# Optimization experiments

Hardware: AMD Instinct MI355X
Metric: run time of the kernel (lower is better)

The kernel has to match this reference:

```python
import math
import jax, jax.numpy as jnp
from jax import lax
import numpy as np

D_MODEL = 1024
BATCH = 8
SEQ = 2048
DEPTH = 2
DEC_BATCH = 128
DEC_SEQ = 1

H_A = 4
DK_A = 128
DV_A = 128
H_B = 4
DK_B = 128
DV_B = 128
CONV_W = 4
CHUNK_A = 64
CHUNK_B = 16
D_FF = -(-8 * D_MODEL // (3 * 256)) * 256
QK_A = H_A * DK_A
V_A = H_A * DV_A
K_B = H_B * DK_B
V_B = H_B * DV_B
CONV_DIM = 2 * QK_A + V_A
MIX_WIDTH = V_A + V_B
IN_SPLITS = (QK_A, QK_A, V_A, V_A, H_A, H_A, K_B, K_B, V_B, V_B)
IN_DIM = sum(IN_SPLITS)
EPS = 1e-6


def _rmsnorm(x, w):
    x32 = x.astype(jnp.float32)
    y = x32 * lax.rsqrt(jnp.mean(x32 * x32, axis=-1, keepdims=True) + EPS)
    return (y * w.astype(jnp.float32)).astype(x.dtype)


def _l2norm(x):
    return x * lax.rsqrt(jnp.sum(x * x, axis=-1, keepdims=True) + EPS)


def _pad_time(t, pad):
    if pad == 0:
        return t
    widths = [(0, 0)] * t.ndim
    widths[1] = (0, pad)
    return jnp.pad(t, widths)


def _to_chunks(t, C):
    Bn, Lp, H = t.shape[:3]
    t = t.reshape((Bn, Lp // C, C, H) + t.shape[3:])
    perm = (1, 0, 3, 2) + tuple(range(4, t.ndim))
    return jnp.transpose(t, perm)


def _from_chunks(o, L):
    n, Bn, H, C, V = o.shape
    return jnp.transpose(o, (1, 0, 3, 2, 4)).reshape(Bn, n * C, H, V)[:, :L]


def _causal_conv(u, buf, w):
    L = u.shape[1]
    full = jnp.concatenate([buf.astype(u.dtype), u], axis=1)
    out = full[:, 0:L] * w[0]
    for j in range(1, CONV_W):
        out = out + full[:, j:j + L] * w[j]
    return jax.nn.silu(out), full[:, full.shape[1] - (CONV_W - 1):]


def _gated_delta_chunked(q, k, v, g, beta, S0):
    Bn, L, H, DK = q.shape
    C = min(CHUNK_A, L)
    n = -(-L // C)
    pad = n * C - L
    q, k, v, g, beta = [_pad_time(t, pad) for t in (q, k, v, g, beta)]
    q = _to_chunks(q * DK ** -0.5, C)
    k = _to_chunks(k, C)
    v = _to_chunks(v, C)
    g = _to_chunks(g, C)
    beta = _to_chunks(beta, C)
    G = jnp.cumsum(g, axis=-1)
    eye = jnp.eye(C, dtype=jnp.float32)
    tril = jnp.tril(jnp.ones((C, C), dtype=bool))
    dec = jnp.exp(jnp.where(tril, G[..., :, None] - G[..., None, :], -jnp.inf))
    kb = k * beta[..., None]
    A = jnp.einsum('nbhik,nbhjk->nbhij', kb, k) * dec * (1.0 - eye)
    T = lax.linalg.triangular_solve(eye + A, jnp.broadcast_to(eye, A.shape), left_side=True, lower=True)
    u = jnp.einsum('nbhij,nbhjv->nbhiv', T, v * beta[..., None])
    w = jnp.einsum('nbhij,nbhjk->nbhik', T, kb * jnp.exp(G)[..., None])
    qk = jnp.einsum('nbhik,nbhjk->nbhij', q, k) * dec
    qd = q * jnp.exp(G)[..., None]
    kd = k * jnp.exp(G[..., -1:] - G)[..., None]
    gl = jnp.exp(G[..., -1])

    def step(S, xs):
        u_c, w_c, qk_c, qd_c, kd_c, gl_c = xs
        v_new = u_c - jnp.einsum('bhck,bhkv->bhcv', w_c, S)
        o = jnp.einsum('bhck,bhkv->bhcv', qd_c, S) + jnp.einsum('bhij,bhjv->bhiv', qk_c, v_new)
        S = S * gl_c[..., None, None] + jnp.einsum('bhck,bhcv->bhkv', kd_c, v_new)
        return S, o

    S, o = lax.scan(step, S0, (u, w, qk, qd, kd, gl))
    return _from_chunks(o, L), S


def _hgrn2_chunked(q, k, v, logf, S0):
    Bn, L, H, DK = q.shape
    C = min(CHUNK_B, L)
    n = -(-L // C)
    pad = n * C - L
    q, k, v, logf = [_to_chunks(_pad_time(t, pad), C) for t in (q, k, v, logf)]
    G = jnp.cumsum(logf, axis=-2)
    tril = jnp.tril(jnp.ones((C, C), dtype=bool))

    def step(S, xs):
        qc, kc, vc, Gc = xs
        diff = Gc[:, :, :, None, :] - Gc[:, :, None, :, :]
        dec = jnp.exp(jnp.where(tril[:, :, None], diff, -jnp.inf))
        A = jnp.sum(qc[:, :, :, None, :] * kc[:, :, None, :, :] * dec, axis=-1)
        o = jnp.einsum('bhik,bhkv->bhiv', qc * jnp.exp(Gc), S) + jnp.einsum('bhij,bhjv->bhiv', A, vc)
        Gl = Gc[:, :, -1:, :]
        S = S * jnp.exp(Gl[:, :, 0, :])[..., None] + jnp.einsum('bhck,bhcv->bhkv', kc * jnp.exp(Gl - Gc), vc)
        return S, o

    S, o = lax.scan(step, S0, (q, k, v, G))
    return _from_chunks(o, L), S


def _layer(x, c, S_a, buf, S_b, lb, w_ada, b_ada, norm1, w_in, conv_w, a_log, dt_bias,
           norm_a, norm_b, w_out, norm2, w_gate, w_up, w_down):
    f32 = jnp.float32
    Bn, L, _ = x.shape
    mods = (jax.nn.silu(c) @ w_ada + b_ada)[:, None, :]
    shift1, scale1, gate1, shift2, scale2, gate2 = jnp.split(mods, 6, axis=-1)
    h = _rmsnorm(x, norm1) * (1 + scale1) + shift1
    proj = h @ w_in
    cuts = np.cumsum(IN_SPLITS)[:-1].tolist()
    qa, ka, va, za, aa, ba, qb, fb, ib, ob = jnp.split(proj, cuts, axis=-1)
    qkv, new_buf = _causal_conv(jnp.concatenate([qa, ka, va], axis=-1), buf, conv_w)
    qkv = qkv.astype(f32)
    qa_, ka_, va_ = jnp.split(qkv, [QK_A, 2 * QK_A], axis=-1)
    qh = _l2norm(qa_.reshape(Bn, L, H_A, DK_A))
    kh = _l2norm(ka_.reshape(Bn, L, H_A, DK_A))
    vh = va_.reshape(Bn, L, H_A, DV_A)
    beta = jax.nn.sigmoid(ba.astype(f32))
    g = -jnp.exp(a_log.astype(f32)) * jax.nn.softplus(aa.astype(f32) + dt_bias.astype(f32))
    o_a, S_a_new = _gated_delta_chunked(qh, kh, vh, g, beta, S_a.astype(f32))
    o_a = _rmsnorm(o_a, norm_a) * jax.nn.silu(za.astype(f32).reshape(Bn, L, H_A, DV_A))
    lbh = lb.astype(f32).reshape(H_B, DK_B)
    f = lbh + (1.0 - lbh) * jax.nn.sigmoid(fb.astype(f32).reshape(Bn, L, H_B, DK_B))
    qbh = jax.nn.silu(qb.astype(f32).reshape(Bn, L, H_B, DK_B))
    ibh = ib.astype(f32).reshape(Bn, L, H_B, DV_B)
    o_b, S_b_new = _hgrn2_chunked(qbh, 1.0 - f, ibh, jnp.log(f), S_b.astype(f32))
    o_b = _rmsnorm(o_b, norm_b) * jax.nn.sigmoid(ob.astype(f32).reshape(Bn, L, H_B, DV_B))
    mix = jnp.concatenate([o_a.reshape(Bn, L, V_A), o_b.reshape(Bn, L, V_B)], axis=-1).astype(x.dtype) @ w_out
    x = x + gate1 * mix
    h = _rmsnorm(x, norm2) * (1 + scale2) + shift2
    x = x + gate2 * ((jax.nn.silu(h @ w_gate) * (h @ w_up)) @ w_down)
    return x, S_a_new, new_buf, S_b_new


def _trunk(x, c, S_a, buf, S_b, lb_all, stacked, norm_f):
    new_a, new_buf, new_b = [], [], []
    for l in range(DEPTH):
        x, sa, bf, sb = _layer(x, c, S_a[l], buf[l], S_b[l], lb_all[l], *[p[l] for p in stacked])
        new_a.append(sa)
        new_buf.append(bf)
        new_b.append(sb)
    return _rmsnorm(x, norm_f), jnp.stack(new_a), jnp.stack(new_buf), jnp.stack(new_b)


def setup_inputs(seed: int = 0) -> dict:
    key = jax.random.key(seed)
    ks = jax.random.split(key, 24)
    f32 = jnp.float32

    def nrm(k, shape, scale):
        return jax.random.normal(k, shape, f32) * scale

    dt = jnp.exp(jax.random.uniform(ks[13], (DEPTH, H_A), f32, math.log(1e-3), math.log(1e-1)))
    return {
        'x_prompt': nrm(ks[0], (BATCH, SEQ, D_MODEL), 1.0),
        'x_sample': nrm(ks[1], (DEC_BATCH, DEC_SEQ, D_MODEL), 1.0),
        'c_prompt': nrm(ks[2], (BATCH, D_MODEL), 1.0),
        'c_sample': nrm(ks[3], (DEC_BATCH, D_MODEL), 1.0),
        'state_delta': nrm(ks[4], (DEPTH, DEC_BATCH, H_A, DK_A, DV_A), 0.3),
        'state_conv': nrm(ks[5], (DEPTH, DEC_BATCH, CONV_W - 1, CONV_DIM), 1.0),
        'state_hgrn': nrm(ks[6], (DEPTH, DEC_BATCH, H_B, DK_B, DV_B), 0.5),
        'w_ada': nrm(ks[7], (DEPTH, D_MODEL, 6 * D_MODEL), 0.5 * D_MODEL ** -0.5),
        'b_ada': nrm(ks[8], (DEPTH, 6 * D_MODEL), 0.01),
        'norm1': 1.0 + nrm(ks[9], (DEPTH, D_MODEL), 0.01),
        'w_in': nrm(ks[10], (DEPTH, D_MODEL, IN_DIM), D_MODEL ** -0.5),
        'conv_w': nrm(ks[11], (DEPTH, CONV_W, CONV_DIM), CONV_W ** -0.5),
        'a_log': jnp.log(jax.random.uniform(ks[12], (DEPTH, H_A), f32, 1.0, 16.0)),
        'dt_bias': dt + jnp.log(-jnp.expm1(-dt)),
        'norm_a': 1.0 + nrm(ks[14], (DEPTH, DV_A), 0.01),
        'norm_b': 1.0 + nrm(ks[15], (DEPTH, DV_B), 0.01),
        'lb_logits': nrm(ks[16], (DEPTH, K_B), 1.0),
        'w_out': nrm(ks[17], (DEPTH, MIX_WIDTH, D_MODEL), MIX_WIDTH ** -0.5),
        'norm2': 1.0 + nrm(ks[18], (DEPTH, D_MODEL), 0.01),
        'w_gate': nrm(ks[19], (DEPTH, D_MODEL, D_FF), D_MODEL ** -0.5),
        'w_up': nrm(ks[20], (DEPTH, D_MODEL, D_FF), D_MODEL ** -0.5),
        'w_down': nrm(ks[21], (DEPTH, D_FF, D_MODEL), D_FF ** -0.5),
        'norm_f': 1.0 + nrm(ks[22], (D_MODEL,), 0.01),
    }


def reference(x_prompt, x_sample, c_prompt, c_sample, state_delta, state_conv, state_hgrn,
              w_ada, b_ada, norm1, w_in, conv_w, a_log, dt_bias, norm_a, norm_b, lb_logits,
              w_out, norm2, w_gate, w_up, w_down, norm_f):
    f32 = jnp.float32
    sm = jax.nn.softmax(lb_logits.astype(f32), axis=0)
    lb_all = jnp.cumsum(sm, axis=0) - sm[0:1]
    stacked = (w_ada, b_ada, norm1, w_in, conv_w, a_log, dt_bias, norm_a, norm_b,
               w_out, norm2, w_gate, w_up, w_down)
    bp = x_prompt.shape[0]
    sa0 = jnp.zeros((DEPTH, bp, H_A, DK_A, DV_A), f32)
    buf0 = jnp.zeros((DEPTH, bp, CONV_W - 1, CONV_DIM), x_prompt.dtype)
    sb0 = jnp.zeros((DEPTH, bp, H_B, DK_B, DV_B), f32)
    y_prompt, delta_p, conv_p, hgrn_p = _trunk(x_prompt, c_prompt, sa0, buf0, sb0, lb_all, stacked, norm_f)
    y_sample, delta_s, conv_s, hgrn_s = _trunk(x_sample, c_sample, state_delta, state_conv, state_hgrn,
                                               lb_all, stacked, norm_f)
    return (y_prompt, y_sample, delta_p, conv_p, hgrn_p, delta_s, conv_s, hgrn_s)
```

## Files before the change

kernel.hip:

```cpp
#include <hip/hip_runtime.h>
#include <hip/hip_cooperative_groups.h>
namespace cg = cooperative_groups;

#define LAS __attribute__((address_space(3)))
#define DI __device__ __forceinline__
typedef unsigned short bf16_t;
typedef short bf16x8 __attribute__((ext_vector_type(8)));
typedef short s16x4 __attribute__((ext_vector_type(4)));
typedef float f32x4 __attribute__((ext_vector_type(4)));
typedef float f32x2 __attribute__((ext_vector_type(2)));
typedef float f32x16 __attribute__((ext_vector_type(16)));
typedef unsigned u32x4 __attribute__((ext_vector_type(4)));
typedef unsigned u32x2 __attribute__((ext_vector_type(2)));
typedef __bf16 bf16x2_t __attribute__((ext_vector_type(2)));

constexpr int MP = 16384, MS = 128, MT = MP + MS, MPAD = 16640;
constexpr int DM = 1024, SEQ = 2048, NB = 8, NH = 4, DH = 128;
constexpr int INW = 4104, NIN = 4096, DFF = 2816, NGU = 5632, CONVD = 1536;
constexpr int NMOD = 6 * DM, MODROWS = NB + MS;
constexpr int NCH = 32, CH = 64;
constexpr float EPS = 1e-6f;
constexpr int PC_QA = 0, PC_KA = 512, PC_VA = 1024, PC_ZA = 1536, PC_QB = 2048, PC_FB = 2560, PC_IB = 3072, PC_OB = 3584;

constexpr size_t SZ_WIN = (size_t)NIN * DM * 2, SZ_WOUT = (size_t)DM * DM * 2, SZ_WGU = (size_t)NGU * DM * 2, SZ_WDN = (size_t)DM * DFF * 2;
// ... 464 lines not shown
    for (int q = 0; q < 3; ++q) { const int rowq = bid * 8 + wave + q * G * 8; if (rowq < MT) NORM_LOADROW(rowq, vn[q]); }
    for (int row = bid * 8 + wave; row < MT; row += G * 8) {
        const float* mr = mods + (size_t)modrow_of(row) * NMOD;
        f32x4 v[4]; float ss = 0.f;
#pragma unroll
        for (int j = 0; j < 4; ++j) { v[j] = vn[0][j]; vn[0][j] = vn[1][j]; vn[1][j] = vn[2][j]; }
        { const int nrow = row + 3 * G * 8; if (nrow < MT) NORM_LOADROW(nrow, vn[2]); }
#pragma unroll
        for (int j = 0; j < 4; ++j) ss += v[j].x * v[j].x + v[j].y * v[j].y + v[j].z * v[j].z + v[j].w * v[j].w;
        const float rs = rsqrtf(wave_sum(ss) * (1.f / DM) + EPS);
        float ab[8];
#pragma unroll
        for (int e = 0; e < 8; ++e) ab[e] = 0.f;
#pragma unroll
        for (int j = 0; j < 4; ++j) { const int col = 4 * (lane + 64 * j);
            const f32x4 w4 = *(const f32x4*)(nw + col), sc = *(const f32x4*)(mr + SCALE + col), sh = *(const f32x4*)(mr + SHIFT + col);
            f32x4 h = v[j] * rs * w4 * (sc + 1.f) + sh;
            u32x2 o; o.x = pk2(h.x, h.y); o.y = pk2(h.z, h.w);
            *(u32x2*)(H + (size_t)row * DM + col) = o;
            if (WHICH == 1) {
#pragma unroll
                for (int e = 0; e < 4; ++e) { const f32x4 a = *(const LAS f32x4*)(wab + (col + e) * 8), b = *(const LAS f32x4*)(wab + (col + e) * 8 + 4); const float hv = h[e];
                    ab[0] += hv * a.x; ab[1] += hv * a.y; ab[2] += hv * a.z; ab[3] += hv * a.w; ab[4] += hv * b.x; ab[5] += hv * b.y; ab[6] += hv * b.z; ab[7] += hv * b.w; }
            }
        }
        if (WHICH == 1) {
#pragma unroll
            for (int e = 0; e < 8; ++e) ab[e] = wave_sum(ab[e]);
            if (lane == 0) { *(f32x4*)(AB + (size_t)row * 8) = (f32x4){ab[0], ab[1], ab[2], ab[3]}; *(f32x4*)(AB + (size_t)row * 8 + 4) = (f32x4){ab[4], ab[5], ab[6], ab[7]}; }
        }
    }
}

constexpr int FIN_ROWS = 9;
DI void phase_final(const Params& P, const XcdBarrier& bar) {
    int tid_ = threadIdx.x; asm volatile("" : "+v"(tid_));
    const int tid = tid_, lane = tid & 63, wave = tid >> 6, G = gridDim.x, bid = blockIdx.x;
    const bf16_t* XB = (const bf16_t*)P.out; float* Y = P.out;
    u32x2 xr[FIN_ROWS][4];
#pragma unroll
    for (int k = 0; k < FIN_ROWS; ++k) { const int row = bid * 8 + wave + k * G * 8;
        if (row < MT) {
#pragma unroll
            for (int j = 0; j < 4; ++j) xr[k][j] = *(const u32x2*)(XB + (size_t)row * DM + 4 * (lane + 64 * j)); } }
    xcd_barrier(bar);
#pragma unroll
    for (int k = 0; k < FIN_ROWS; ++k) { const int row = bid * 8 + wave + k * G * 8;
        if (row < MT) {
            f32x4 v[4]; float ss = 0.f;
#pragma unroll
            for (int j = 0; j < 4; ++j) { v[j] = (f32x4){bflo(xr[k][j].x), bfhi(xr[k][j].x), bflo(xr[k][j].y), bfhi(xr[k][j].y)}; ss += v[j].x * v[j].x + v[j].y * v[j].y + v[j].z * v[j].z + v[j].w * v[j].w; }
            const float rs = rsqrtf(wave_sum(ss) * (1.f / DM) + EPS);
#pragma unroll
            for (int j = 0; j < 4; ++j) { const int col = 4 * (lane + 64 * j); const f32x4 w4 = *(const f32x4*)(P.norm_f + col); *(f32x4*)(Y + (size_t)row * DM + col) = v[j] * rs * w4; } } }
}
#define MFMA16(a, b, c) __builtin_amdgcn_mfma_f32_16x16x32_bf16((a), (b), (c), 0, 0, 0)
#define MFMA32(a, b, c) __builtin_amdgcn_mfma_f32_32x32x16_bf16((a), (b), (c), 0, 0, 0)
DI bf16x8 lds_frag16(const LAS unsigned char* p) { return *(const LAS bf16x8*)p; }

constexpr int CD_SCAL = 0;
constexpr int CD_A = 1024;
constexpr int CD_TB = CD_A + 64 * 272;
constexpr int CD_QN = CD_TB + 64 * 144;
constexpr int CD_KN = CD_QN + 64 * 272;
constexpr int CD_VBT = CD_KN + 64 * 272;
constexpr int CD_KBGT = CD_VBT + 128 * 144;
constexpr int CD_KDT = CD_KBGT + 128 * 144;
constexpr int CD_END = CD_KDT + 128 * 136;
static_assert(CD_END <= LDS_BYTES, "phase C delta LDS");
constexpr int CH_TOT = 0;
constexpr int CH_QH = 2048;
constexpr int CH_KH = CH_QH + 64 * 272;
constexpr int CH_KTT = CH_KH + 160 * 272;
constexpr int CH_VT = CH_KTT + 128 * 144;
constexpr int CH_AB = CH_VT + 128 * 144;
constexpr int CH_END = CH_AB + 64 * 144;
static_assert(CH_END <= LDS_BYTES, "phase C hgrn LDS");

struct DeltaIn { unsigned xr[3][11]; float aa, ba; };
DI void delta_load(const Params& P, int b, int h, int c, DeltaIn& in) {
    int tid_ = threadIdx.x; asm volatile("" : "+v"(tid_));
    const int lane = tid_ & 63, t0 = (tid_ >> 6) * 8;
    const bf16_t* PROJ = (const bf16_t*)(P.ws + WS_PROJ);
    const float* AB = (const float*)(P.ws + WS_AB);
    const int R0 = b * SEQ + c * CH;
#pragma unroll
    for (int m = 0; m < 3; ++m)
// ... 1 lines not shown
        for (int j = 0; j < 11; ++j) { const int t = t0 - 3 + j; in.xr[m][j] = (c > 0 || t >= 0) ? *(const unsigned*)(PROJ + (size_t)(R0 + t) * NIN + m * 512 + h * DH + 2 * lane) : 0u; }
    in.aa = AB[(size_t)(R0 + lane) * 8 + h]; in.ba = AB[(size_t)(R0 + lane) * 8 + 4 + h];
}
DI void chunk_delta(const Params& P, int l, int b, int h, int c, LAS unsigned char* lds, const DeltaIn& in) {
    int tid_ = threadIdx.x; asm volatile("" : "+v"(tid_));
    const int tid = tid_, lane = tid & 63, wave = tid >> 6;
    unsigned char* ws = P.ws;
    const int R0 = b * SEQ + c * CH;
    unsigned char* pack = ws + WS_DPACK + (size_t)((b * NH + h) * NCH + c) * DPACK_STRIDE;
    LAS float* scal = (LAS float*)(lds + CD_SCAL);
    const int t0 = wave * 8;
    if (wave == 0) {
        const float aa = in.aa, ba = in.ba;
        const float xx = aa + P.dt_bias[l * NH + h];
        const float sp = xx > 20.f ? xx : log1pf(expf(xx));
        float g = -expf(P.a_log[l * NH + h]) * sp;
        const float beta = 1.f / (1.f + expf(-ba));
        float Gc = g;
#pragma unroll
        for (int o = 1; o < 64; o <<= 1) { const float t = __shfl_up(Gc, o); if (lane >= o) Gc += t; }
        const float Gl = __shfl(Gc, 63);
        scal[lane] = beta; scal[64 + lane] = Gc; scal[128 + lane] = expf(Gc); scal[192 + lane] = expf(Gl - Gc);
        if (lane == 0) *(float*)(pack + DP_GL) = expf(Gl);
    }
    __syncthreads();
    {
        const float* cw = P.conv_w + (size_t)l * 4 * CONVD;
#pragma unroll
        for (int m = 0; m < 3; ++m) {
            const int chan = m * 512 + h * DH + 2 * lane;
            f32x2 w[4];
#pragma unroll
            for (int j = 0; j < 4; ++j) w[j] = *(const f32x2*)(cw + j * CONVD + chan);
            unsigned pa[2][4], pb[2][4];
#pragma unroll
            for (int tt = 0; tt < 8; ++tt) {
                const int t = t0 + tt;
                const f32x2 x0 = {bflo(in.xr[m][tt]), bfhi(in.xr[m][tt])}, x1 = {bflo(in.xr[m][tt + 1]), bfhi(in.xr[m][tt + 1])}, x2 = {bflo(in.xr[m][tt + 2]), bfhi(in.xr[m][tt + 2])}, x3 = {bflo(in.xr[m][tt + 3]), bfhi(in.xr[m][tt + 3])};
                f32x2 y = x0 * w[0] + x1 * w[1] + x2 * w[2] + x3 * w[3];
                y.x = siluf_(y.x); y.y = siluf_(y.y);
                if (c == NCH - 1 && t >= CH - 3) *(f32x2*)(P.out + OUT_CP + ((size_t)(l * NB + b) * 3 + (t - (CH - 3))) * CONVD + chan) = x3;
                const float beta = scal[t], eG = scal[128 + t], eGl = scal[192 + t];
                if (m == 0) {
                    const float rs = rsqrtf(wave_sum(y.x * y.x + y.y * y.y) + EPS) * 0.08838834764831845f;
                    y = y * rs;
                    *(LAS unsigned*)(lds + CD_QN + t * 272 + 4 * lane) = pk2(y.x, y.y);
                    *(unsigned*)(pack + DP_QD + t * R128 + 4 * lane) = pk2(y.x * eG, y.y * eG);
                } else if (m == 1) {
                    const float rs = rsqrtf(wave_sum(y.x * y.x + y.y * y.y) + EPS);
                    y = y * rs;
                    *(LAS unsigned*)(lds + CD_KN + t * 272 + 4 * lane) = pk2(y.x, y.y);
                    const float s1 = beta * eG;
                    if (tt & 1) { pa[0][tt >> 1] |= (unsigned)f2bf(y.x * s1) << 16; pa[1][tt >> 1] |= (unsigned)f2bf(y.y * s1) << 16; pb[0][tt >> 1] |= (unsigned)f2bf(y.x * eGl) << 16; pb[1][tt >> 1] |= (unsigned)f2bf(y.y * eGl) << 16; }
                    else { pa[0][tt >> 1] = f2bf(y.x * s1); pa[1][tt >> 1] = f2bf(y.y * s1); pb[0][tt >> 1] = f2bf(y.x * eGl); pb[1][tt >> 1] = f2bf(y.y * eGl); }
                } else {
                    if (tt & 1) { pa[0][tt >> 1] |= (unsigned)f2bf(y.x * beta) << 16; pa[1][tt >> 1] |= (unsigned)f2bf(y.y * beta) << 16; }
                    else { pa[0][tt >> 1] = f2bf(y.x * beta); pa[1][tt >> 1] = f2bf(y.y * beta); }
                }
            }
            if (m == 1) {
#pragma unroll
                for (int e = 0; e < 2; ++e) {
                    *(LAS u32x4*)(lds + CD_KBGT + (2 * lane + e) * 144 + 2 * t0) = (u32x4){pa[e][0], pa[e][1], pa[e][2], pa[e][3]};
                    *(LAS u32x2*)(lds + CD_KDT + (2 * lane + e) * 136 + 2 * t0) = (u32x2){pb[e][0], pb[e][1]};
                    *(LAS u32x2*)(lds + CD_KDT + (2 * lane + e) * 136 + 2 * t0 + 8) = (u32x2){pb[e][2], pb[e][3]};
                }
            } else if (m == 2) {
#pragma unroll
                for (int e = 0; e < 2; ++e) *(LAS u32x4*)(lds + CD_VBT + (2 * lane + e) * 144 + 2 * t0) = (u32x4){pa[e][0], pa[e][1], pa[e][2], pa[e][3]};
            }
        }
    }
    __syncthreads();
    {
        const int fr = lane & 15, fq = lane >> 4;
#pragma unroll
        for (int e = 0; e < 2; ++e) {
            const int ti = (2 * wave + e) >> 2, tj = (2 * wave + e) & 3;
            f32x4 acc = {0.f, 0.f, 0.f, 0.f};
            if (tj <= ti) {
#pragma unroll
                for (int ks = 0; ks < 4; ++ks) {
                    const bf16x8 a = lds_frag16(lds + CD_KN + (16 * tj + fr) * 272 + (32 * ks + 8 * fq) * 2);
                    const bf16x8 bq = lds_frag16(lds + CD_QN + (16 * ti + fr) * 272 + (32 * ks + 8 * fq) * 2);
                    acc = MFMA16(a, bq, acc);
                }
            }
            {
                const int i = 16 * ti + fr; const float Gi = scal[64 + i]; float r[4];
#pragma unroll
                for (int jj = 0; jj < 4; ++jj) { const int j = 16 * tj + 4 * fq + jj; r[jj] = (j <= i) ? acc[jj] * __expf(Gi - scal[64 + j]) : 0.f; }
                u32x2 o; o.x = pk2(r[0], r[1]); o.y = pk2(r[2], r[3]);
                *(u32x2*)(pack + DP_QK + i * R64 + (16 * tj + 4 * fq) * 2) = o;
            }
            if (tj <= ti) {
                f32x4 acc2 = {0.f, 0.f, 0.f, 0.f};
#pragma unroll
                for (int ks = 0; ks < 4; ++ks) {
                    const bf16x8 a = lds_frag16(lds + CD_KN + (16 * ti + fr) * 272 + (32 * ks + 8 * fq) * 2);
                    const bf16x8 bk = lds_frag16(lds + CD_KN + (16 * tj + fr) * 272 + (32 * ks + 8 * fq) * 2);
                    acc2 = MFMA16(a, bk, acc2);
                }
// ... 270 lines not shown
            float ss_ = 0.f; \
            _Pragma("unroll") for (int q_ = 0; q_ < 16; ++q_) ss_ += o_[q_] * o_[q_]; \
            ss_ += dpp_<0xB1>(ss_); ss_ += dpp_<0x4E>(ss_); ss_ += dpp_<0x141>(ss_); \
            const float rs_ = rsqrtf(ss_ * (1.f / DH) + EPS); \
            unsigned pk_[8]; \
            _Pragma("unroll") for (int q_ = 0; q_ < 8; ++q_) { const unsigned w_ = gz_[2 * p_ + (q_ >> 2)][q_ & 3]; \
                pk_[q_] = pk2(o_[2 * q_] * rs_ * nwv[2 * q_] * bflo(w_), o_[2 * q_ + 1] * rs_ * nwv[2 * q_ + 1] * bfhi(w_)); } \
            bf16_t* mp_ = MIX + (size_t)(R0_ + t) * DM + (DELTA ? 0 : 512) + h * DH + 16 * (lane & 7); \
            *(u32x4*)mp_ = (u32x4){pk_[0], pk_[1], pk_[2], pk_[3]}; *(u32x4*)(mp_ + 8) = (u32x4){pk_[4], pk_[5], pk_[6], pk_[7]}; } } while (0)
    if (wave < 4) {
        const int dv0 = 32 * wave;
        f32x16 S[4];
#pragma unroll
        for (int a = 0; a < 4; ++a)
#pragma unroll
            for (int i = 0; i < 16; ++i) S[a][i] = 0.f;
        for (int c = 0; c < NCH; ++c) {
            BAR_LDS();
            bf16x8 Spk[4][2];
#pragma unroll
            for (int a = 0; a < 4; ++a)
#pragma unroll
                for (int s = 0; s < 2; ++s) Spk[a][s] = pack_acc(S[a], s);
            f32x16 O[2], V[2]; bf16x8 Vpk[2][2];
#pragma unroll
            for (int mt = 0; mt < 2; ++mt)
#pragma unroll
                for (int i = 0; i < 16; ++i) O[mt][i] = 0.f;
            constexpr int NG = DELTA ? 14 : 4;
            bf16x8 fb[2][4];
#define LOAD_GROUP(g_, f_) do { \
                _Pragma("unroll") for (int i_ = 0; i_ < 4; ++i_) { \
                    if ((g_) < 8) f_[i_] = lds_frag32(lds + ((g_) < 4 ? DP_QD : DP_NW) + (32 * (i_ & 1) + r) * R128 + 64 * ((g_) & 3), 16 * (i_ >> 1) + 4 * hh); \
                    else if ((g_) < 10) f_[i_] = lds_frag32(lds + DP_QK + (32 * (i_ & 1) + r) * R64 + 64 * ((g_) - 8), 16 * (i_ >> 1) + 4 * hh); \
                    else f_[i_] = lds_frag32(lds + DP_KDT + (32 * i_ + r) * R64 + 64 * (((g_) - 10) >> 1), 16 * (((g_) - 10) & 1) + 4 * hh); } } while (0)
            LOAD_GROUP(0, fb[0]);
            if (DELTA) {
#pragma unroll
                for (int mt = 0; mt < 2; ++mt)
#pragma unroll
                    for (int g = 0; g < 4; ++g) { const u32x2 u = *(const LAS u32x2*)(lds + DP_UT + (dv0 + r) * R64 + (32 * mt + 8 * g + 4 * hh) * 2);
                        V[mt][4 * g + 0] = bflo(u.x); V[mt][4 * g + 1] = bfhi(u.x); V[mt][4 * g + 2] = bflo(u.y); V[mt][4 * g + 3] = bfhi(u.y); }
            }
            float gl = 1.f; if (DELTA) gl = *(const LAS float*)(lds + DP_GL);
#pragma unroll
            for (int g = 0; g < NG; ++g) {
                if (g + 1 < NG) LOAD_GROUP(g + 1, fb[(g + 1) & 1]);
                __builtin_amdgcn_sched_barrier(0);
                if (g == 8) {
#pragma unroll
                    for (int mt = 0; mt < 2; ++mt)
#pragma unroll
                        for (int s = 0; s < 2; ++s) Vpk[mt][s] = pack_acc(V[mt], s);
                }
                if (g == 10) {
#pragma unroll
                    for (int a = 0; a < 4; ++a)
#pragma unroll
                        for (int i = 0; i < 16; ++i) S[a][i] *= gl;
                }
#pragma unroll
                for (int i = 0; i < 4; ++i) {
                    if (g < 4) O[i & 1] = MFMA32(fb[g & 1][i], Spk[g][i >> 1], O[i & 1]);
                    else if (g < 8) V[i & 1] = MFMA32(fb[g & 1][i], Spk[g - 4][i >> 1], V[i & 1]);
                    else if (g < 10) O[i & 1] = MFMA32(fb[g & 1][i], Vpk[g - 8][i >> 1], O[i & 1]);
                    else S[i] = MFMA32(fb[g & 1][i], Vpk[(g - 10) >> 1][(g - 10) & 1], S[i]);
                }
                __builtin_amdgcn_sched_barrier(0);
            }
#undef LOAD_GROUP
            if (!DELTA) {
#pragma unroll
                for (int a = 0; a < 4; ++a)
#pragma unroll
                    for (int g = 0; g < 4; ++g) { const f32x4 d4 = *(const LAS f32x4*)(dvec + 32 * a + 8 * g + 4 * hh);
#pragma unroll
                        for (int e = 0; e < 4; ++e) { const int i = 4 * g + e; const unsigned w = *(const LAS unsigned*)(lds + SS_BLOC + (((wave * 4 + a) * 8 + (i >> 1)) * 64 + lane) * 4); S[a][i] = d4[e] * S[a][i] + ((i & 1) ? bfhi(w) : bflo(w)); } }
            }
#pragma unroll
            for (int mt = 0; mt < 2; ++mt)
#pragma unroll
                for (int i = 0; i < 16; ++i) obuf[(c & 1) * (SS_OBUF_SZ / 4) + (32 * mt + (i & 3) + 8 * (i >> 2) + 4 * hh) * 132 + dv0 + r] = O[mt][i];
            BAR_LDS();
        }
        float* so = P.out + (DELTA ? OUT_DP : OUT_HP) + ((size_t)(l * NB + b) * NH + h) * DH * DH;
#pragma unroll
        for (int a = 0; a < 4; ++a)
#pragma unroll
            for (int i = 0; i < 16; ++i) so[(size_t)(32 * a + (i & 3) + 8 * (i >> 2) + 4 * hh) * DH + dv0 + r] = S[a][i];
    } else {
        const int tl0 = tid - 256, lane0 = lane;
        u32x4 stgA[DELTA ? 19 : 12]; float dnA = 0.f;
#define LD_IMG(cc_, stg_, dn_) do { int tl = tl0; asm volatile("" : "+v"(tl)); \
            if (DELTA) { const unsigned char* pack = ws + WS_DPACK + (size_t)(bh * NCH + (cc_)) * DPACK_STRIDE; \
                _Pragma("unroll") for (int i = 0; i < 19; ++i) { const int e = tl + 256 * i; if (i < 18 || e < DP_BYTES / 16) stg_[i] = *(const u32x4*)(pack + e * 16); } \
            } else { const unsigned char* hp = ws + WS_HPACK + (size_t)(bh * NCH + (cc_)) * HPACK_STRIDE; const int R1 = b * SEQ + (cc_) * CH; \
                _Pragma("unroll") for (int i = 0; i < 4; ++i) { const int e = tl + 256 * i; stg_[i] = *(const u32x4*)(PROJ + (size_t)(R1 + (e >> 4)) * NIN + PC_QB + h * DH + (e & 15) * 8); } \
                _Pragma("unroll") for (int i = 0; i < 8; ++i) stg_[4 + i] = *(const u32x4*)(hp + (tl + 256 * i) * 16); \
// ... 122 lines not shown
            float ss = o.x * o.x + o.y * o.y + o.z * o.z + o.w * o.w;
#pragma unroll
            for (int m = 1; m < 32; m <<= 1) ss += __shfl_xor(ss, m);
            const float rs = rsqrtf(ss * (1.f / DH) + EPS);
            const f32x4 nw = *(const f32x4*)(P.norm_b + l * DH + 4 * tid);
            const u32x2 zz = *(const u32x2*)(PROJ + (size_t)row * NIN + PC_OB + h * DH + 4 * tid);
            u32x2 w; w.x = pk2(o.x * rs * nw.x * bflo(zz.x), o.y * rs * nw.y * bfhi(zz.x)); w.y = pk2(o.z * rs * nw.z * bflo(zz.y), o.w * rs * nw.w * bfhi(zz.y));
            *(u32x2*)(MIX + (size_t)row * DM + 512 + h * DH + 4 * tid) = w;
        }
        __syncthreads();
    }
}

DI void phase_scan(const Params& P, int l, LAS unsigned char* lds) {
    const int G = gridDim.x, bid = blockIdx.x;
    const int step = (G > 64) ? (bid < 64 ? (1 << 30) : G - 64) : G;
    for (int j = bid; j < 64 + MS * NH; j += step) {
        if (j < 32) { scan_prompt<true>(P, l, j, lds);
#ifdef REP_SD
            scan_prompt<true>(P, l, j, lds);
#endif
        }
        else if (j < 64) scan_prompt<false>(P, l, j - 32, lds);
        else { sample_item(P, l, (j - 64) >> 2, (j - 64) & 3, lds);
#ifdef REP_SS
            sample_item(P, l, (j - 64) >> 2, (j - 64) & 3, lds);
#endif
        }
    }
    if (l == 0) { if (G > 64) { if (bid >= 64) phase0_rest(P, lds, bid - 64, G - 64); } else phase0_rest(P, lds, bid, G); }
}
DI bf16x8 gl_frag16(const bf16_t* p) { return *(const bf16x8*)p; }
template <int KIND, int KS, bool IN_F32 = false>
DI void sgemm_phase(const Params& P, int l, const bf16_t* A, const bf16_t* Bt, int N  , const void* xin_s, const float* gate, LAS unsigned char* lds, int first_blk = 0) {
    int tid_ = threadIdx.x; asm volatile("" : "+v"(tid_));
    const int tid = tid_, lane = tid & 63, wave = tid >> 6, fr = lane & 15, fq = lane >> 4;
    constexpr int NC = KIND == 0 ? 4 : 2, NACC = KIND == 1 ? 2 : 4, K = 256 * KS;
    const int ncg = N / (16 * NC), nunits = 8 * ncg;
    unsigned char* ws = P.ws;
    LAS f32x4* red = (LAS f32x4*)lds;
    if ((int)blockIdx.x < first_blk) return;
    for (int unit = blockIdx.x - first_blk; unit < nunits; unit += gridDim.x - first_blk) {
        const int rt = unit % 8, cg = unit / 8, n0 = cg * 16 * NC;
        f32x4 acc[NACC];
#pragma unroll
        for (int i = 0; i < NACC; ++i) acc[i] = (f32x4){0.f, 0.f, 0.f, 0.f};
        const bf16_t* ap = A + (size_t)(16 * rt + fr) * K + wave * (32 * KS) + 8 * fq;
        const bf16_t* bp[NC];
#pragma unroll
        for (int ct = 0; ct < NC; ++ct) { const int c = n0 + 16 * ct + fr; const int brow = KIND == 2 ? 256 * (c >> 7) + (c & 127) : c; bp[ct] = Bt + (size_t)brow * K + wave * (32 * KS) + 8 * fq; }
#pragma unroll
        for (int ks = 0; ks < KS; ++ks) {
            const bf16x8 a = gl_frag16(ap + 32 * ks);
#pragma unroll
            for (int ct = 0; ct < NC; ++ct) {
                acc[ct] = MFMA16(gl_frag16(bp[ct] + 32 * ks), a, acc[ct]);
                if (KIND == 2) acc[2 + ct] = MFMA16(gl_frag16(bp[ct] + (size_t)128 * K + 32 * ks), a, acc[2 + ct]);
            }
        }
#pragma unroll
        for (int i = 0; i < NACC; ++i) red[(wave * NACC + i) * 64 + lane] = acc[i];
        __syncthreads();
        if (wave < NC) {
            const int ct = wave;
            f32x4 s0 = (f32x4){0.f, 0.f, 0.f, 0.f}, s1 = (f32x4){0.f, 0.f, 0.f, 0.f};
#pragma unroll
            for (int w = 0; w < 8; ++w) { s0 += red[(w * NACC + ct) * 64 + lane]; if (KIND == 2) s1 += red[(w * NACC + 2 + ct) * 64 + lane]; }
            const int m = 16 * rt + fr, row = MP + m, col = n0 + 16 * ct + 4 * fq;
            if (KIND == 0) { const int tile = col >> 8; if (tile == 6 || tile == 7) { for (int j = 0; j < 4; ++j) s0[j] = siluf_(s0[j]); } else if (tile >= 14) { for (int j = 0; j < 4; ++j) s0[j] = sigmoidf_(s0[j]); }
                u32x2 o; o.x = pk2(s0[0], s0[1]); o.y = pk2(s0[2], s0[3]); *(u32x2*)((bf16_t*)(ws + WS_PROJ) + (size_t)row * NIN + col) = o; }
            else if (KIND == 1) { f32x4 xv; if (IN_F32) xv = *(const f32x4*)((const float*)xin_s + (size_t)m * DM + col); else { const u32x2 w = *(const u32x2*)((const bf16_t*)xin_s + (size_t)m * DM + col); xv = (f32x4){bflo(w.x), bfhi(w.x), bflo(w.y), bfhi(w.y)}; }
                const f32x4 gv = *(const f32x4*)(gate + (size_t)(NB + m) * NMOD + col); const f32x4 r = xv + gv * s0;
                u32x2 o; o.x = pk2(r.x, r.y); o.y = pk2(r.z, r.w); *(u32x2*)((bf16_t*)P.out + (size_t)row * DM + col) = o; }
            else { float r[4];
#pragma unroll
                for (int j = 0; j < 4; ++j) r[j] = siluf_(s0[j]) * s1[j];
                u32x2 o; o.x = pk2(r[0], r[1]); o.y = pk2(r[2], r[3]); *(u32x2*)((bf16_t*)(ws + WS_PROJ) + (size_t)row * DFF + col) = o; }
        }
        __syncthreads();
    }
}
#ifndef GEMM_SP2
#define GEMM_SP2 true
#endif
#ifndef GEMM_ALIGN
#define GEMM_ALIGN true
#endif
constexpr int NPHASE = 18;
#ifndef N_LAUNCH_MODE
#define N_LAUNCH_MODE 1
#endif

DI void run_phase(const Params& P, int ph, LAS unsigned char* lds) {
    unsigned char* ws = P.ws;
    const int G = gridDim.x;
    {
        if (ph == 0) phase0(P, lds);
        else {
            const int l = (ph - 1) >> 3, k = (ph - 1) & 7;
            bf16_t* H = (bf16_t*)(ws + WS_H);
            bf16_t* PROJ = (bf16_t*)(ws + WS_PROJ);
            const float* mods = (const float*)(ws + WS_MODS) + (size_t)l * MODROWS * NMOD;
            bf16_t* XB = (bf16_t*)P.out;
            if (k == 0) { if (l == 0) phase_norm<1>(P, 0, lds); else phase_norm<1>(P, 1, lds); }
            else if (k == 1) {
                pg8::Gemm g{H, (const bf16_t*)(ws + WS_WIN + l * SZ_WIN), MP, NIN, DM}; pg8::StaticOrder S; S.init(MP, NIN, G, (int)blockIdx.x);
                pg8::EpiProj E{PROJ, NIN};
                pg8::gemm_phase<pg8::EpiProj, pg8::StaticOrder, GEMM_ALIGN, GEMM_SP2>(lds, g, S, E);
                sgemm_phase<0, 4>(P, l, H + (size_t)MP * DM, (const bf16_t*)(ws + WS_WIN + l * SZ_WIN), NIN, nullptr, nullptr, lds);
            }
            else if (k == 2) phase_chunks(P, l, lds);
            else if (k == 3) phase_scan(P, l, lds);
            else if (k == 4) {
                pg8::Gemm g{H, (const bf16_t*)(ws + WS_WOUT + l * SZ_WOUT), MP, DM, DM}; pg8::StaticOrder S; S.init(MP, DM, G, (int)blockIdx.x);
                if (l == 0) { pg8::EpiRes<true> E{P.x_prompt, XB, mods + 2 * DM}; pg8::gemm_phase<pg8::EpiRes<true>, pg8::StaticOrder, GEMM_ALIGN, GEMM_SP2>(lds, g, S, E);
                    sgemm_phase<1, 4, true>(P, l, H + (size_t)MP * DM, (const bf16_t*)(ws + WS_WOUT + l * SZ_WOUT), DM, P.x_sample, mods + 2 * DM, lds); }
                else { pg8::EpiRes<false> E{XB, XB, mods + 2 * DM}; pg8::gemm_phase<pg8::EpiRes<false>, pg8::StaticOrder, GEMM_ALIGN, GEMM_SP2>(lds, g, S, E);
                    sgemm_phase<1, 4, false>(P, l, H + (size_t)MP * DM, (const bf16_t*)(ws + WS_WOUT + l * SZ_WOUT), DM, XB + (size_t)MP * DM, mods + 2 * DM, lds); }
            }
            else if (k == 5) phase_norm<2>(P, l, lds);
            else if (k == 6) {
                pg8::Gemm g{H, (const bf16_t*)(ws + WS_WGU + l * SZ_WGU), MP, NGU, DM}; pg8::StaticOrder S; S.init(MP, NGU, G, (int)blockIdx.x);
                pg8::EpiSwiGLU E{PROJ, DFF};
                pg8::gemm_phase<pg8::EpiSwiGLU, pg8::StaticOrder, GEMM_ALIGN, GEMM_SP2>(lds, g, S, E);
                sgemm_phase<2, 4>(P, l, H + (size_t)MP * DM, (const bf16_t*)(ws + WS_WGU + l * SZ_WGU), DFF, nullptr, nullptr, lds, ((MP / 256) * (NGU / 256)) % G);
            }
            else {
                pg8::Gemm g{PROJ, (const bf16_t*)(ws + WS_WDN + l * SZ_WDN), MP, DM, DFF}; pg8::StaticOrder S; S.init(MP, DM, G, (int)blockIdx.x);
                pg8::EpiRes<false> E{XB, XB, mods + 5 * DM};
                pg8::gemm_phase<pg8::EpiRes<false>, pg8::StaticOrder, GEMM_ALIGN, GEMM_SP2>(lds, g, S, E);
                sgemm_phase<1, 11, false>(P, l, PROJ + (size_t)MP * DFF, (const bf16_t*)(ws + WS_WDN + l * SZ_WDN), DM, XB + (size_t)MP * DM, mods + 5 * DM, lds);
            }
        }
    }
}

__global__ void __launch_bounds__(512, 2) fwd_kernel(Params P) {
    extern __shared__ __attribute__((aligned(16))) unsigned char lds_raw[];
    LAS unsigned char* lds = (LAS unsigned char*)lds_raw;
    cg::grid_group grid = cg::this_grid();
    unsigned char* ws = P.ws;
    XcdBarrier bar; bar.bar = (unsigned*)(ws + WS_BAR); bar.x = 0; bar.st = nullptr;
    if (P.ph_hi - P.ph_lo > 1) {
        volatile LAS unsigned* st = (volatile LAS unsigned*)(lds + LDS_MISC);
        if (threadIdx.x < 2) st[threadIdx.x] = 0u;
        __syncthreads();
        bar = xcd_barrier_post((unsigned*)(ws + WS_BAR), st);
    }
    for (int ph = P.ph_lo; ph < P.ph_hi; ++ph) {
        Params Q = P;
        size_t z0 = 0; asm volatile("" : "+s"(z0)); Q.ws = P.ws + z0; Q.out = P.out + z0;
        if (ph == NPHASE - 1) phase_final(Q, bar); else run_phase(Q, ph, lds);
#ifdef REP_MASK
        if ((REP_MASK >> ph) & 1) run_phase(Q, ph, lds);
#endif
#ifdef REP_BAR
        if (ph + 1 < P.ph_hi && ph > 0) { xcd_barrier(bar); }
#endif
        if (ph + 1 < P.ph_hi) { if (P.ph_lo < 0) { __threadfence(); grid.sync(); } else xcd_barrier(bar); }
    }
}

extern "C" void kernel_launch(void* const* d_in, const int* in_sizes, int n_in, void* d_out, int out_size, void* d_ws, size_t ws_size, hipStream_t stream) {
    static int grid = 0;
    if (grid == 0) {
        if (n_in != 23 || (size_t)out_size != OUT_END || ws_size < WS_END) { grid = -1; }
        else {
            int dev = 0, cus = 0, per_cu = 0;
            if (hipGetDevice(&dev) != hipSuccess || hipDeviceGetAttribute(&cus, hipDeviceAttributeMultiprocessorCount, dev) != hipSuccess) grid = -1;
            else if (hipFuncSetAttribute((const void*)fwd_kernel, hipFuncAttributeMaxDynamicSharedMemorySize, LDS_BYTES) != hipSuccess) grid = -1;
            else if (hipOccupancyMaxActiveBlocksPerMultiprocessor(&per_cu, (const void*)fwd_kernel, 512, LDS_BYTES) != hipSuccess || per_cu < 1) grid = -1;
            else if ((long)cus * 8 * FIN_ROWS < MT) grid = -1;
            else grid = cus;
        }
    }
    if (grid < 0) { (void)hipMemsetAsync(d_out, 0xFF, (size_t)out_size * 4, stream); return; }
    (void)hipMemsetAsync((unsigned char*)d_ws + WS_BAR, 0, 16384, stream);
    Params p{};
    p.x_prompt = (const float*)d_in[0]; p.x_sample = (const float*)d_in[1]; p.c_prompt = (const float*)d_in[2]; p.c_sample = (const float*)d_in[3];
    p.state_delta = (const float*)d_in[4]; p.state_conv = (const float*)d_in[5]; p.state_hgrn = (const float*)d_in[6];
    p.w_ada = (const float*)d_in[7]; p.b_ada = (const float*)d_in[8]; p.norm1 = (const float*)d_in[9]; p.w_in = (const float*)d_in[10];
    p.conv_w = (const float*)d_in[11]; p.a_log = (const float*)d_in[12]; p.dt_bias = (const float*)d_in[13]; p.norm_a = (const float*)d_in[14];
    p.norm_b = (const float*)d_in[15]; p.lb_logits = (const float*)d_in[16]; p.w_out = (const float*)d_in[17]; p.norm2 = (const float*)d_in[18];
    p.w_gate = (const float*)d_in[19]; p.w_up = (const float*)d_in[20]; p.w_down = (const float*)d_in[21]; p.norm_f = (const float*)d_in[22];
    p.out = (float*)d_out; p.ws = (unsigned char*)d_ws;
#if N_LAUNCH_MODE == 1
    p.ph_lo = 0; p.ph_hi = NPHASE;
    void* args[] = {&p};
    (void)hipLaunchCooperativeKernel((const void*)fwd_kernel, dim3(grid), dim3(512), args, LDS_BYTES, stream);
#else
    for (int ph = 0; ph < NPHASE; ++ph) { p.ph_lo = ph; p.ph_hi = ph + 1; hipLaunchKernelGGL(fwd_kernel, dim3(grid), dim3(512), LDS_BYTES, stream, p); }
#endif
}
```

Measured before the change: 1.670 ms.

## Write last-layer FFN residual to workspace so final norm avoids in-place barrier

The last layer's down-projection residual epilogue now writes into a separate workspace buffer (H) instead of the bf16 alias over the output. The final RMSNorm can then read from workspace and write fp32 output without the extra grid-wide barrier that guarded in-place aliasing, using a 3-deep register prefetch loop over rows. It also drops the grid-size restriction tied to rows per block. In addition, the delta chunk kernel stores conv-output K/V transposes directly as scalar bf16 LDS writes instead of packing them in registers, and skips MFMAs and loads for a zero (masked) quadrant in the intra-chunk QK·V product. The scalar 16-bit LDS stores may raise LDS instruction count.

```diff
diff --git a/kernel.hip b/kernel.hip
--- a/kernel.hip
+++ b/kernel.hip
@@ -520,27 +520,30 @@
     }
 }
 
-constexpr int FIN_ROWS = 9;
-DI void phase_final(const Params& P, const XcdBarrier& bar) {
+DI void phase_final(const Params& P) {
     int tid_ = threadIdx.x; asm volatile("" : "+v"(tid_));
     const int tid = tid_, lane = tid & 63, wave = tid >> 6, G = gridDim.x, bid = blockIdx.x;
-    const bf16_t* XB = (const bf16_t*)P.out; float* Y = P.out;
-    u32x2 xr[FIN_ROWS][4];
-#pragma unroll
-    for (int k = 0; k < FIN_ROWS; ++k) { const int row = bid * 8 + wave + k * G * 8;
-        if (row < MT) {
-#pragma unroll
-            for (int j = 0; j < 4; ++j) xr[k][j] = *(const u32x2*)(XB + (size_t)row * DM + 4 * (lane + 64 * j)); } }
-    xcd_barrier(bar);
-#pragma unroll
-    for (int k = 0; k < FIN_ROWS; ++k) { const int row = bid * 8 + wave + k * G * 8;
-        if (row < MT) {
-            f32x4 v[4]; float ss = 0.f;
-#pragma unroll
-            for (int j = 0; j < 4; ++j) { v[j] = (f32x4){bflo(xr[k][j].x), bfhi(xr[k][j].x), bflo(xr[k][j].y), bfhi(xr[k][j].y)}; ss += v[j].x * v[j].x + v[j].y * v[j].y + v[j].z * v[j].z + v[j].w * v[j].w; }
-            const float rs = rsqrtf(wave_sum(ss) * (1.f / DM) + EPS);
-#pragma unroll
-            for (int j = 0; j < 4; ++j) { const int col = 4 * (lane + 64 * j); const f32x4 w4 = *(const f32x4*)(P.norm_f + col); *(f32x4*)(Y + (size_t)row * DM + col) = v[j] * rs * w4; } } }
+    const bf16_t* XS = (const bf16_t*)(P.ws + WS_H); float* Y = P.out;
+    u32x2 xn[3][4];
+#define FIN_LOAD(row_, dst_) do { _Pragma("unroll") for (int j = 0; j < 4; ++j) dst_[j] = *(const u32x2*)(XS + (size_t)(row_) * DM + 4 * (lane + 64 * j)); } while (0)
+#pragma unroll
+    for (int q = 0; q < 3; ++q) { const int rowq = bid * 8 + wave + q * G * 8; if (rowq < MT) FIN_LOAD(rowq, xn[q]); }
+    f32x4 w4[4];
+#pragma unroll
+    for (int j = 0; j < 4; ++j) w4[j] = *(const f32x4*)(P.norm_f + 4 * (lane + 64 * j));
+    for (int row = bid * 8 + wave; row < MT; row += G * 8) {
+        u32x2 x[4];
+#pragma unroll
+        for (int j = 0; j < 4; ++j) { x[j] = xn[0][j]; xn[0][j] = xn[1][j]; xn[1][j] = xn[2][j]; }
+        { const int nrow = row + 3 * G * 8; if (nrow < MT) FIN_LOAD(nrow, xn[2]); }
+        f32x4 v[4]; float ss = 0.f;
+#pragma unroll
+        for (int j = 0; j < 4; ++j) { v[j] = (f32x4){bflo(x[j].x), bfhi(x[j].x), bflo(x[j].y), bfhi(x[j].y)}; ss += v[j].x * v[j].x + v[j].y * v[j].y + v[j].z * v[j].z + v[j].w * v[j].w; }
+        const float rs = rsqrtf(wave_sum(ss) * (1.f / DM) + EPS);
+#pragma unroll
+        for (int j = 0; j < 4; ++j) *(f32x4*)(Y + (size_t)row * DM + 4 * (lane + 64 * j)) = v[j] * rs * w4[j];
+    }
+#undef FIN_LOAD
 }
 #define MFMA16(a, b, c) __builtin_amdgcn_mfma_f32_16x16x32_bf16((a), (b), (c), 0, 0, 0)
 #define MFMA32(a, b, c) __builtin_amdgcn_mfma_f32_32x32x16_bf16((a), (b), (c), 0, 0, 0)
@@ -608,7 +611,6 @@
             f32x2 w[4];
 #pragma unroll
             for (int j = 0; j < 4; ++j) w[j] = *(const f32x2*)(cw + j * CONVD + chan);
-            unsigned pa[2][4], pb[2][4];
 #pragma unroll
             for (int tt = 0; tt < 8; ++tt) {
                 const int t = t0 + tt;
@@ -627,23 +629,14 @@
                     y = y * rs;
                     *(LAS unsigned*)(lds + CD_KN + t * 272 + 4 * lane) = pk2(y.x, y.y);
                     const float s1 = beta * eG;
-                    if (tt & 1) { pa[0][tt >> 1] |= (unsigned)f2bf(y.x * s1) << 16; pa[1][tt >> 1] |= (unsigned)f2bf(y.y * s1) << 16; pb[0][tt >> 1] |= (unsigned)f2bf(y.x * eGl) << 16; pb[1][tt >> 1] |= (unsigned)f2bf(y.y * eGl) << 16; }
-                    else { pa[0][tt >> 1] = f2bf(y.x * s1); pa[1][tt >> 1] = f2bf(y.y * s1); pb[0][tt >> 1] = f2bf(y.x * eGl); pb[1][tt >> 1] = f2bf(y.y * eGl); }
+                    *(LAS unsigned short*)(lds + CD_KBGT + (2 * lane) * 144 + 2 * t) = f2bf(y.x * s1);
+                    *(LAS unsigned short*)(lds + CD_KBGT + (2 * lane + 1) * 144 + 2 * t) = f2bf(y.y * s1);
+                    *(LAS unsigned short*)(lds + CD_KDT + (2 * lane) * 136 + 2 * t) = f2bf(y.x * eGl);
+                    *(LAS unsigned short*)(lds + CD_KDT + (2 * lane + 1) * 136 + 2 * t) = f2bf(y.y * eGl);
                 } else {
-                    if (tt & 1) { pa[0][tt >> 1] |= (unsigned)f2bf(y.x * beta) << 16; pa[1][tt >> 1] |= (unsigned)f2bf(y.y * beta) << 16; }
-                    else { pa[0][tt >> 1] = f2bf(y.x * beta); pa[1][tt >> 1] = f2bf(y.y * beta); }
+                    *(LAS unsigned short*)(lds + CD_VBT + (2 * lane) * 144 + 2 * t) = f2bf(y.x * beta);
+                    *(LAS unsigned short*)(lds + CD_VBT + (2 * lane + 1) * 144 + 2 * t) = f2bf(y.y * beta);
                 }
-            }
-            if (m == 1) {
-#pragma unroll
-                for (int e = 0; e < 2; ++e) {
-                    *(LAS u32x4*)(lds + CD_KBGT + (2 * lane + e) * 144 + 2 * t0) = (u32x4){pa[e][0], pa[e][1], pa[e][2], pa[e][3]};
-                    *(LAS u32x2*)(lds + CD_KDT + (2 * lane + e) * 136 + 2 * t0) = (u32x2){pb[e][0], pb[e][1]};
-                    *(LAS u32x2*)(lds + CD_KDT + (2 * lane + e) * 136 + 2 * t0 + 8) = (u32x2){pb[e][2], pb[e][3]};
-                }
-            } else if (m == 2) {
-#pragma unroll
-                for (int e = 0; e < 2; ++e) *(LAS u32x4*)(lds + CD_VBT + (2 * lane + e) * 144 + 2 * t0) = (u32x4){pa[e][0], pa[e][1], pa[e][2], pa[e][3]};
             }
         }
     }
@@ -980,7 +973,7 @@
 #define LOAD_GROUP(g_, f_) do { \
                 _Pragma("unroll") for (int i_ = 0; i_ < 4; ++i_) { \
                     if ((g_) < 8) f_[i_] = lds_frag32(lds + ((g_) < 4 ? DP_QD : DP_NW) + (32 * (i_ & 1) + r) * R128 + 64 * ((g_) & 3), 16 * (i_ >> 1) + 4 * hh); \
-                    else if ((g_) < 10) f_[i_] = lds_frag32(lds + DP_QK + (32 * (i_ & 1) + r) * R64 + 64 * ((g_) - 8), 16 * (i_ >> 1) + 4 * hh); \
+                    else if ((g_) < 10) { if ((g_) == 8 || (i_ & 1)) f_[i_] = lds_frag32(lds + DP_QK + (32 * (i_ & 1) + r) * R64 + 64 * ((g_) - 8), 16 * (i_ >> 1) + 4 * hh); }     \
                     else f_[i_] = lds_frag32(lds + DP_KDT + (32 * i_ + r) * R64 + 64 * (((g_) - 10) >> 1), 16 * (((g_) - 10) & 1) + 4 * hh); } } while (0)
             LOAD_GROUP(0, fb[0]);
             if (DELTA) {
@@ -1011,7 +1004,7 @@
                 for (int i = 0; i < 4; ++i) {
                     if (g < 4) O[i & 1] = MFMA32(fb[g & 1][i], Spk[g][i >> 1], O[i & 1]);
                     else if (g < 8) V[i & 1] = MFMA32(fb[g & 1][i], Spk[g - 4][i >> 1], V[i & 1]);
-                    else if (g < 10) O[i & 1] = MFMA32(fb[g & 1][i], Vpk[g - 8][i >> 1], O[i & 1]);
+                    else if (g < 10) { if (g == 8 || (i & 1)) O[i & 1] = MFMA32(fb[g & 1][i], Vpk[g - 8][i >> 1], O[i & 1]); }
                     else S[i] = MFMA32(fb[g & 1][i], Vpk[(g - 10) >> 1][(g - 10) & 1], S[i]);
                 }
                 __builtin_amdgcn_sched_barrier(0);
@@ -1200,7 +1193,7 @@
 }
 DI bf16x8 gl_frag16(const bf16_t* p) { return *(const bf16x8*)p; }
 template <int KIND, int KS, bool IN_F32 = false>
-DI void sgemm_phase(const Params& P, int l, const bf16_t* A, const bf16_t* Bt, int N  , const void* xin_s, const float* gate, LAS unsigned char* lds, int first_blk = 0) {
+DI void sgemm_phase(const Params& P, int l, const bf16_t* A, const bf16_t* Bt, int N  , const void* xin_s, const float* gate, LAS unsigned char* lds, int first_blk = 0, bf16_t* xout_s = nullptr) {
     int tid_ = threadIdx.x; asm volatile("" : "+v"(tid_));
     const int tid = tid_, lane = tid & 63, wave = tid >> 6, fr = lane & 15, fq = lane >> 4;
     constexpr int NC = KIND == 0 ? 4 : 2, NACC = KIND == 1 ? 2 : 4, K = 256 * KS;
@@ -1239,7 +1232,7 @@
                 u32x2 o; o.x = pk2(s0[0], s0[1]); o.y = pk2(s0[2], s0[3]); *(u32x2*)((bf16_t*)(ws + WS_PROJ) + (size_t)row * NIN + col) = o; }
             else if (KIND == 1) { f32x4 xv; if (IN_F32) xv = *(const f32x4*)((const float*)xin_s + (size_t)m * DM + col); else { const u32x2 w = *(const u32x2*)((const bf16_t*)xin_s + (size_t)m * DM + col); xv = (f32x4){bflo(w.x), bfhi(w.x), bflo(w.y), bfhi(w.y)}; }
                 const f32x4 gv = *(const f32x4*)(gate + (size_t)(NB + m) * NMOD + col); const f32x4 r = xv + gv * s0;
-                u32x2 o; o.x = pk2(r.x, r.y); o.y = pk2(r.z, r.w); *(u32x2*)((bf16_t*)P.out + (size_t)row * DM + col) = o; }
+                u32x2 o; o.x = pk2(r.x, r.y); o.y = pk2(r.z, r.w); *(u32x2*)((xout_s ? xout_s : (bf16_t*)P.out + (size_t)MP * DM) + (size_t)m * DM + col) = o; }
             else { float r[4];
 #pragma unroll
                 for (int j = 0; j < 4; ++j) r[j] = siluf_(s0[j]) * s1[j];
@@ -1295,9 +1288,10 @@
             }
             else {
                 pg8::Gemm g{PROJ, (const bf16_t*)(ws + WS_WDN + l * SZ_WDN), MP, DM, DFF}; pg8::StaticOrder S; S.init(MP, DM, G, (int)blockIdx.x);
-                pg8::EpiRes<false> E{XB, XB, mods + 5 * DM};
+                bf16_t* XO = (l == 1) ? H : XB;
+                pg8::EpiRes<false> E{XB, XO, mods + 5 * DM};
                 pg8::gemm_phase<pg8::EpiRes<false>, pg8::StaticOrder, GEMM_ALIGN, GEMM_SP2>(lds, g, S, E);
-                sgemm_phase<1, 11, false>(P, l, PROJ + (size_t)MP * DFF, (const bf16_t*)(ws + WS_WDN + l * SZ_WDN), DM, XB + (size_t)MP * DM, mods + 5 * DM, lds);
+                sgemm_phase<1, 11, false>(P, l, PROJ + (size_t)MP * DFF, (const bf16_t*)(ws + WS_WDN + l * SZ_WDN), DM, XB + (size_t)MP * DM, mods + 5 * DM, lds, 0, XO + (size_t)MP * DM);
             }
         }
     }
@@ -1318,7 +1312,7 @@
     for (int ph = P.ph_lo; ph < P.ph_hi; ++ph) {
         Params Q = P;
         size_t z0 = 0; asm volatile("" : "+s"(z0)); Q.ws = P.ws + z0; Q.out = P.out + z0;
-        if (ph == NPHASE - 1) phase_final(Q, bar); else run_phase(Q, ph, lds);
+        if (ph == NPHASE - 1) phase_final(Q); else run_phase(Q, ph, lds);
 #ifdef REP_MASK
         if ((REP_MASK >> ph) & 1) run_phase(Q, ph, lds);
 #endif
@@ -1338,7 +1332,6 @@
             if (hipGetDevice(&dev) != hipSuccess || hipDeviceGetAttribute(&cus, hipDeviceAttributeMultiprocessorCount, dev) != hipSuccess) grid = -1;
             else if (hipFuncSetAttribute((const void*)fwd_kernel, hipFuncAttributeMaxDynamicSharedMemorySize, LDS_BYTES) != hipSuccess) grid = -1;
             else if (hipOccupancyMaxActiveBlocksPerMultiprocessor(&per_cu, (const void*)fwd_kernel, 512, LDS_BYTES) != hipSuccess || per_cu < 1) grid = -1;
-            else if ((long)cus * 8 * FIN_ROWS < MT) grid = -1;
             else grid = cus;
         }
     }
```

New measurement: 1.640 ms. About the same (-1.8%).
